# Kernel optimization log

Measured on AMD Instinct MI355X. Metric: run time of the kernel, lower is better.

## Reference

```python
import math
import jax
import jax.numpy as jnp
from jax import lax
import numpy as np


D_MODEL = 1024
BATCH = 8
SEQ = 4096
DEPTH = 2

CHUNK = 64
N_BRANCH = 4
BRANCH_W = 512
SGU_BLOCK = 128
SGU_GROUPS = 4
SGU_GW = BRANCH_W // SGU_GROUPS
LRU_W = BRANCH_W
LRU_HEADS = 8
LRU_HD = LRU_W // LRU_HEADS
LRU_CONV = 4
LRU_C = 8.0
GDN_HEADS = 4
GDN_DK = 128
GDN_DV = 128
GDN_CONV = 4
POOL_WINDOWS = (2, 4, 8, 16)
POOL_GROUPS = 4
POOL_GW = BRANCH_W // POOL_GROUPS
D_FF = 2816
EPS = 1e-6
IN_SIZES = (BRANCH_W, BRANCH_W, LRU_W, LRU_W, GDN_HEADS * GDN_DK, GDN_HEADS * GDN_DK,
            GDN_HEADS * GDN_DV, GDN_HEADS * GDN_DV, GDN_HEADS, GDN_HEADS, BRANCH_W,
            N_BRANCH * D_MODEL)
P_IN = sum(IN_SIZES)


F32 = jnp.float32


def rms_norm(x, g):
    xf = x.astype(F32)
    y = xf * lax.rsqrt(jnp.mean(xf * xf, axis=-1, keepdims=True) + EPS)
    return (y * g.astype(F32)).astype(x.dtype)


def swiglu(h, wg, wu, wd):
    a = jnp.einsum('bsd,df->bsf', h, wg)
    b = jnp.einsum('bsd,df->bsf', h, wu)
    return jnp.einsum('bsf,fd->bsd', jax.nn.silu(a) * b, wd)


def causal_dwconv(x, w):
    K = w.shape[0]
    S = x.shape[1]
    xp = jnp.pad(x, ((0, 0), (K - 1, 0), (0, 0)))
    y = xp[:, 0:S] * w[0]
    for k in range(1, K):
        y = y + xp[:, k:k + S] * w[k]
    return y


def l2norm(t):
    return t * lax.rsqrt(jnp.sum(t * t, axis=-1, keepdims=True) + EPS)


def sgu_mixer(u, v, ln_g, ln_b, w_s, b_s):
    B, S, _ = u.shape
    u = jax.nn.gelu(u)
    vf = jax.nn.gelu(v).astype(F32)
    mu = jnp.mean(vf, axis=-1, keepdims=True)
    var = jnp.mean(jnp.square(vf - mu), axis=-1, keepdims=True)
    vn = (vf - mu) * lax.rsqrt(var + EPS) * ln_g.astype(F32) + ln_b.astype(F32)
    n = S // SGU_BLOCK
    vb = vn.reshape(B, n, SGU_BLOCK, SGU_GROUPS, SGU_GW)
    pos_chunk = jnp.arange(SGU_BLOCK) // CHUNK
    mask = pos_chunk[:, None] >= pos_chunk[None, :]
    w = jnp.where(mask[None], w_s.astype(F32), 0.0)
    mixed = jnp.einsum('gij,bnjgc->bnigc', w, vb) + b_s.astype(F32).T[None, None, :, :, None]
    return u * mixed.reshape(B, S, BRANCH_W).astype(u.dtype)


def rglru_mixer(xb, gate, conv_w, conv_b, wa, ba, wx, bx, lam):
    B, S, _ = xb.shape
    xc = (causal_dwconv(xb, conv_w) + conv_b).astype(F32)
    xh = xc.reshape(B, S, LRU_HEADS, LRU_HD)
    r = jax.nn.sigmoid(jnp.einsum('bshi,hij->bshj', xh, wa.astype(F32)).reshape(B, S, LRU_W) + ba.astype(F32))
    i = jax.nn.sigmoid(jnp.einsum('bshi,hij->bshj', xh, wx.astype(F32)).reshape(B, S, LRU_W) + bx.astype(F32))
    log_a = -LRU_C * r * jax.nn.softplus(-lam.astype(F32))
    a = jnp.exp(log_a)
    mult = jnp.sqrt(-jnp.expm1(2.0 * log_a))
    b = mult * (i * xc)

    def combine(left, right):
        a1, b1 = left
        a2, b2 = right
        return a1 * a2, a2 * b1 + b2

    _, h = lax.associative_scan(combine, (a, b), axis=1)
    return (h * jax.nn.gelu(gate.astype(F32))).astype(xb.dtype)


def gated_deltanet_mixer(q, k, v, z, beta_pre, alpha_pre, conv_w, a_log, dt_bias, norm_g):
    B, S, _ = q.shape
    H, C = GDN_HEADS, CHUNK
    n = S // C
    qkv = jax.nn.silu(causal_dwconv(jnp.concatenate([q, k, v], axis=-1), conv_w)).astype(F32)
    q, k, v = jnp.split(qkv, [H * GDN_DK, 2 * H * GDN_DK], axis=-1)
    q = l2norm(q.reshape(B, S, H, GDN_DK)) * (GDN_DK ** -0.5)
    k = l2norm(k.reshape(B, S, H, GDN_DK))
    v = v.reshape(B, S, H, GDN_DV)
    beta = jax.nn.sigmoid(beta_pre.astype(F32))
    g = -jnp.exp(a_log.astype(F32)) * jax.nn.softplus(alpha_pre.astype(F32) + dt_bias.astype(F32))

    def chunks(t):
        t = t.reshape((B, n, C, H) + t.shape[3:])
        return jnp.moveaxis(t, 3, 1)

    qc, kc, vc = chunks(q), chunks(k), chunks(v)
    bc, gc = chunks(beta), chunks(g)
    gcum = jnp.cumsum(gc, axis=-1)
    idx = jnp.arange(C)
    incl = idx[:, None] >= idx[None, :]
    strict = idx[:, None] > idx[None, :]
    decay = jnp.exp(jnp.where(incl, gcum[..., :, None] - gcum[..., None, :], -jnp.inf))
    kb = kc * bc[..., None]
    a_mat = jnp.where(strict, jnp.einsum('bhnid,bhnjd->bhnij', kb, kc) * decay, 0.0)
    eye = jnp.eye(C, dtype=F32)
    t_mat = lax.linalg.triangular_solve(eye + a_mat, jnp.broadcast_to(eye, a_mat.shape),
                                        left_side=True, lower=True, unit_diagonal=True)
    u = jnp.einsum('bhnij,bhnjd->bhnid', t_mat, vc * bc[..., None])
    w = jnp.einsum('bhnij,bhnjd->bhnid', t_mat, kb * jnp.exp(gcum)[..., None])
    attn = jnp.where(incl, jnp.einsum('bhnid,bhnjd->bhnij', qc, kc) * decay, 0.0)

    def step(state, inp):
        q_i, k_i, u_i, w_i, g_i, attn_i = inp
        v_new = u_i - jnp.einsum('bhcd,bhde->bhce', w_i, state)
        o = (jnp.einsum('bhcd,bhde->bhce', q_i * jnp.exp(g_i)[..., None], state)
             + jnp.einsum('bhij,bhje->bhie', attn_i, v_new))
        g_last = g_i[..., -1]
        state = (state * jnp.exp(g_last)[..., None, None]
                 + jnp.einsum('bhcd,bhce->bhde', k_i * jnp.exp(g_last[..., None] - g_i)[..., None], v_new))
        return state, o

    xs = tuple(jnp.moveaxis(t, 2, 0) for t in (qc, kc, u, w, gcum, attn))
    state0 = jnp.zeros((B, H, GDN_DK, GDN_DV), F32)
    _, o = lax.scan(step, state0, xs)
    o = jnp.transpose(o, (1, 0, 3, 2, 4)).reshape(B, S, H, GDN_DV)
    o = o * lax.rsqrt(jnp.mean(o * o, axis=-1, keepdims=True) + EPS) * norm_g.astype(F32)
    o = o * jax.nn.silu(z.astype(F32).reshape(B, S, H, GDN_DV))
    return o.reshape(B, S, H * GDN_DV).astype(z.dtype)


def pool_mixer(xd, w_pool, scale):
    B, S, _ = xd.shape
    xf = xd.astype(F32).reshape(B, S, POOL_GROUPS, POOL_GW)
    cs = jnp.cumsum(xf, axis=1)
    t = jnp.arange(S)
    outs = []
    for gi, win in enumerate(POOL_WINDOWS):
        c = cs[:, :, gi]
        prev = jnp.pad(c, ((0, 0), (win, 0), (0, 0)))[:, :S]
        cnt = jnp.minimum(t + 1, win).astype(F32)[None, :, None]
        outs.append((c - prev) / cnt - xf[:, :, gi])
    pooled = jnp.stack(outs, axis=2)
    y = jnp.einsum('bsgc,gcd->bsgd', pooled, w_pool.astype(F32)).reshape(B, S, BRANCH_W)
    return (y * scale.astype(F32)).astype(xd.dtype)


def setup_inputs(seed: int = 0) -> dict:
    key = jax.random.key(seed)
    ks = iter(jax.random.split(key, 40))
    L, D = DEPTH, D_MODEL

    def nrm(shape, scale):
        return jax.random.normal(next(ks), shape, F32) * scale

    def gain(shape):
        return 1.0 + 0.02 * jax.random.normal(next(ks), shape, F32)

    x = jax.random.normal(next(ks), (BATCH, SEQ, D), F32)
    ff1_norm = gain((L, D))
    ff1_wg = nrm((L, D, D_FF), D ** -0.5)
    ff1_wu = nrm((L, D, D_FF), D ** -0.5)
    ff1_wd = nrm((L, D_FF, D), D_FF ** -0.5)
    mix_norm = gain((L, D))
    w_in = nrm((L, D, P_IN), D ** -0.5)
    sgu_ln_g = gain((L, BRANCH_W))
    sgu_ln_b = nrm((L, BRANCH_W), 0.02)
    sgu_w = nrm((L, SGU_GROUPS, SGU_BLOCK, SGU_BLOCK), 0.5 * SGU_BLOCK ** -0.5)
    sgu_b = 1.0 + nrm((L, SGU_GROUPS, SGU_BLOCK), 0.1)
    lru_conv_w = nrm((L, LRU_CONV, LRU_W), LRU_CONV ** -0.5)
    lru_conv_b = nrm((L, LRU_W), 0.02)
    lru_wa = nrm((L, LRU_HEADS, LRU_HD, LRU_HD), LRU_HD ** -0.5)
    lru_ba = nrm((L, LRU_W), 0.02)
    lru_wx = nrm((L, LRU_HEADS, LRU_HD, LRU_HD), LRU_HD ** -0.5)
    lru_bx = nrm((L, LRU_W), 0.02)
    a_c = jax.random.uniform(next(ks), (L, LRU_W), F32, minval=0.9, maxval=0.999)
    a_base = a_c ** (1.0 / LRU_C)
    lru_lambda = jnp.log(a_base) - jnp.log1p(-a_base)
    gdn_conv_w = nrm((L, GDN_CONV, GDN_HEADS * (2 * GDN_DK + GDN_DV)), GDN_CONV ** -0.5)
    gdn_a_log = jnp.log(jax.random.uniform(next(ks), (L, GDN_HEADS), F32, minval=1.0, maxval=16.0))
    lo, hi = math.log(1e-3), math.log(1e-1)
    dt = jnp.exp(jax.random.uniform(next(ks), (L, GDN_HEADS), F32) * (hi - lo) + lo)
    gdn_dt_bias = dt + jnp.log(-jnp.expm1(-dt))
    gdn_norm_g = gain((L, GDN_DV))
    pool_w = nrm((L, POOL_GROUPS, POOL_GW, POOL_GW), POOL_GW ** -0.5)
    pool_scale = 1.0 + nrm((L, BRANCH_W), 0.1)
    w_branch = nrm((L, N_BRANCH, BRANCH_W, D), BRANCH_W ** -0.5)
    w_out = nrm((L, D, D), D ** -0.5)
    ff2_norm = gain((L, D))
    ff2_wg = nrm((L, D, D_FF), D ** -0.5)
    ff2_wu = nrm((L, D, D_FF), D ** -0.5)
    ff2_wd = nrm((L, D_FF, D), D_FF ** -0.5)
    final_norm = gain((D,))
    return {'x': x, 'ff1_norm': ff1_norm, 'ff1_wg': ff1_wg, 'ff1_wu': ff1_wu, 'ff1_wd': ff1_wd,
            'mix_norm': mix_norm, 'w_in': w_in, 'sgu_ln_g': sgu_ln_g, 'sgu_ln_b': sgu_ln_b,
            'sgu_w': sgu_w, 'sgu_b': sgu_b, 'lru_conv_w': lru_conv_w, 'lru_conv_b': lru_conv_b,
            'lru_wa': lru_wa, 'lru_ba': lru_ba, 'lru_wx': lru_wx, 'lru_bx': lru_bx,
            'lru_lambda': lru_lambda, 'gdn_conv_w': gdn_conv_w, 'gdn_a_log': gdn_a_log,
            'gdn_dt_bias': gdn_dt_bias, 'gdn_norm_g': gdn_norm_g, 'pool_w': pool_w,
            'pool_scale': pool_scale, 'w_branch': w_branch, 'w_out': w_out,
            'ff2_norm': ff2_norm, 'ff2_wg': ff2_wg, 'ff2_wu': ff2_wu, 'ff2_wd': ff2_wd,
            'final_norm': final_norm}


def reference(x, ff1_norm, ff1_wg, ff1_wu, ff1_wd, mix_norm, w_in, sgu_ln_g, sgu_ln_b,
              sgu_w, sgu_b, lru_conv_w, lru_conv_b, lru_wa, lru_ba, lru_wx, lru_bx,
              lru_lambda, gdn_conv_w, gdn_a_log, gdn_dt_bias, gdn_norm_g, pool_w,
              pool_scale, w_branch, w_out, ff2_norm, ff2_wg, ff2_wu, ff2_wd, final_norm):
    B, S, _ = x.shape
    split_at = np.cumsum(IN_SIZES)[:-1].tolist()
    for l in range(DEPTH):
        x = x + 0.5 * swiglu(rms_norm(x, ff1_norm[l]), ff1_wg[l], ff1_wu[l], ff1_wd[l])
        h = rms_norm(x, mix_norm[l])
        proj = jnp.einsum('bsd,dp->bsp', h, w_in[l])
        (a_u, a_v, b_x, b_g, c_q, c_k, c_v, c_z, c_beta, c_alpha, d_x,
         gate_pre) = jnp.split(proj, split_at, axis=-1)
        y_a = sgu_mixer(a_u, a_v, sgu_ln_g[l], sgu_ln_b[l], sgu_w[l], sgu_b[l])
        y_b = rglru_mixer(b_x, b_g, lru_conv_w[l], lru_conv_b[l], lru_wa[l], lru_ba[l],
                          lru_wx[l], lru_bx[l], lru_lambda[l])
        y_c = gated_deltanet_mixer(c_q, c_k, c_v, c_z, c_beta, c_alpha, gdn_conv_w[l],
                                   gdn_a_log[l], gdn_dt_bias[l], gdn_norm_g[l])
        y_d = pool_mixer(d_x, pool_w[l], pool_scale[l])
        ys = jnp.stack([y_a, y_b, y_c, y_d], axis=2)
        br = jnp.einsum('bsgc,gcd->bsgd', ys, w_branch[l])
        gates = jax.nn.sigmoid(gate_pre.astype(F32)).astype(x.dtype).reshape(B, S, N_BRANCH, D_MODEL)
        merged = jnp.sum(gates * br, axis=2)
# ... rest of the reference not shown
```

## Files before the change

### kernel.hip

```cpp
#include <hip/hip_runtime.h>
#include <hip/hip_cooperative_groups.h>
#include <cstdio>
namespace cg = cooperative_groups;

#ifndef MULTI_LAUNCH
#define MULTI_LAUNCH 0
#endif

#ifndef PH_MASK
#define PH_MASK 0xFFFFF
#endif
#define PHON(k) if constexpr ((PH_MASK >> (k)) & 1)
#define LAS __attribute__((address_space(3)))
typedef unsigned short bf16_t;
typedef short bf16x8 __attribute__((ext_vector_type(8)));
typedef short bf16x4 __attribute__((ext_vector_type(4)));
typedef float f32x4 __attribute__((ext_vector_type(4)));
typedef unsigned u32x4 __attribute__((ext_vector_type(4)));
typedef unsigned u32x2 __attribute__((ext_vector_type(2)));

constexpr int T = 32768, D = 1024, DFF = 2816, NSLAB = 2, TS = T / NSLAB, SEQ = 4096, PW = 8960, PIN = 8712;
constexpr int PC_AU = 0, PC_AV = 512, PC_BX = 1024, PC_BG = 1536, PC_CQ = 2048, PC_CK = 2560, PC_CV = 3072, PC_CZ = 3584, PC_DX = 4096, PC_GATE = 4608, PC_AB = 8704;
constexpr float EPS = 1e-6f;
constexpr int NTHR = 512;
// ... 728 lines not shown
#pragma unroll
        for (int ks = 0; ks < 4; ++ks) af[ks] = *(const LAS bf16x8*)(Xi + (it * 16 + fr) * 136 + ks * 32 + fq * 8);
        const int i = it * 16 + fr; const float gci = gc[i], bti = bt[i];
#pragma unroll
        for (int jt = 0; jt < 4; ++jt) {
            f32x4 acc = (f32x4){0.f, 0.f, 0.f, 0.f};
#pragma unroll
            for (int ks = 0; ks < 4; ++ks) { const bf16x8 bf = *(const LAS bf16x8*)(Kl + (jt * 16 + fr) * 136 + ks * 32 + fq * 8); acc = __builtin_amdgcn_mfma_f32_16x16x32_bf16(bf, af[ks], acc, 0, 0, 0); }
            float v[4];
#pragma unroll
            for (int jj = 0; jj < 4; ++jj) { const int j = jt * 16 + fq * 4 + jj; const float dec = (i >= j) ? __expf(gci - gc[j]) : 0.f;
                v[jj] = which ? acc[jj] * dec : ((i > j) ? bti * acc[jj] * dec : 0.f); }
            if (which) { u32x2 o; o.x = cvt_pk_bf16(v[0], v[1]); o.y = cvt_pk_bf16(v[2], v[3]); *(u32x2*)(GA + (size_t)(t0 + i) * 256 + hh * 64 + jt * 16 + fq * 4) = o; }
            else *(LAS f32x4*)(Am + i * 64 + jt * 16 + fq * 4) = (f32x4){v[0], v[1], v[2], v[3]};
        }
    }
    __syncthreads();
    {
        LAS bf16_t* KDT = Ql;
#pragma unroll
        for (int e = 0; e < 16; ++e) KDT[(d0 + e) * 68 + t] = f2bf(kdv[e]);
    }
    if (tid < 256) {
        float x[64];
        int lz; asm volatile("v_mov_b32 %0, 0" : "=v"(lz));
        const LAS float* Amz = Am + lz;
#pragma unroll
        for (int i = 0; i < 64; ++i) x[i] = 0.f;
#pragma unroll
        for (int i = 0; i < 64; ++i) {
            float s = RHS[i * 260 + tid], s1 = 0.f, s2 = 0.f, s3 = 0.f;
#pragma unroll
            for (int j4 = 0; j4 < (i + 3) / 4; ++j4) { const f32x4 a4 = *(const LAS f32x4*)(Amz + i * 64 + j4 * 4);
                s -= a4[0] * x[j4 * 4]; s1 -= a4[1] * x[j4 * 4 + 1]; s2 -= a4[2] * x[j4 * 4 + 2]; s3 -= a4[3] * x[j4 * 4 + 3]; }
            s = (s + s1) + (s2 + s3);
            x[i] = s; RHS[i * 260 + tid] = s;
        }
    }
    __syncthreads();
    {
        const int seg = tid & 7;
        const LAS float* xr = RHS + t * 260 + seg * 32;
        bf16_t* dst = ((seg < 4) ? GU : GW) + (size_t)(t0 + t) * 512 + hh * 128 + (seg & 3) * 32;
#pragma unroll
        for (int q = 0; q < 4; ++q) { const f32x4 a = *(const LAS f32x4*)(xr + q * 8), b = *(const LAS f32x4*)(xr + q * 8 + 4);
            u32x4 w; w.x = cvt_pk_bf16(a[0], a[1]); w.y = cvt_pk_bf16(a[2], a[3]); w.z = cvt_pk_bf16(b[0], b[1]); w.w = cvt_pk_bf16(b[2], b[3]); *(u32x4*)(dst + q * 8) = w; }
        const LAS bf16_t* kr = Ql + (2 * t + (seg >> 2)) * 68 + (seg & 3) * 16;
        const u32x2 k0 = *(const LAS u32x2*)kr, k1 = *(const LAS u32x2*)(kr + 4), k2 = *(const LAS u32x2*)(kr + 8), k3 = *(const LAS u32x2*)(kr + 12);
        bf16_t* kdst = GK + (size_t)(t0 + t) * 512 + hh * 128 + seg * 16;
        *(u32x4*)kdst = (u32x4){k0.x, k0.y, k1.x, k1.y}; *(u32x4*)(kdst + 8) = (u32x4){k2.x, k2.y, k3.x, k3.y};
    }
    __syncthreads();
}

template <int OFF> __device__ __forceinline__ void dsr64(u32x2& d, unsigned addr) { asm volatile("ds_read_b64 %0, %1 offset:%2" : "=v"(d) : "v"(addr), "n"(OFF)); }
__device__ __forceinline__ void lgkm_wait8(u32x2& a, u32x2& b, u32x2& c, u32x2& d, u32x2& e, u32x2& f, u32x2& g, u32x2& h) {
    asm volatile("s_waitcnt lgkmcnt(0)" : "+v"(a), "+v"(b), "+v"(c), "+v"(d), "+v"(e), "+v"(f), "+v"(g), "+v"(h)); }
template <int RS  , int NK, int NM> struct FragSet { u32x2 lo[NK][NM], hi[NK][NM]; };
__device__ __forceinline__ void gdn_scan(LAS unsigned char* lds, const unsigned char* ws, float* oraw, const float* edec, int chain) {
    const int tid = ltid(), wid = __builtin_amdgcn_readfirstlane(tid >> 6), lane = tid & 63, fr = lane & 15, fq = lane >> 4;
    const int bl = chain >> 5, hh = (chain >> 3) & 3, es = chain & 7, e0 = es * 16;
    constexpr int BUF = 64512, O_W = 0, O_Q = 17408, O_KT = 34816, O_AT = 53248, O_U = 62464, O_PS = 2 * BUF, O_PV = 2 * BUF + 4096;
    const unsigned rb = (unsigned)(bl * 64) * 64u;
    const bool stager = (wid >= 2);
    unsigned soff[11];
#pragma unroll
    for (int i = 0; i < 11; ++i) {
        const int blk = (wid - 2) + 6 * i;
        const int q = blk * 64 + lane;
        unsigned o = 0u;
        if (stager && blk < 63) {
            if (q < 1088) { const int row = q / 17, pc = min(q % 17, 15); o = (unsigned)(WS_GDW + ((size_t)(rb + row) * 512 + hh * 128 + pc * 8) * 2); }
            else if (q < 2176) { const int q2 = q - 1088, row = q2 / 17, pc = min(q2 % 17, 15); o = (unsigned)(WS_GDQ + ((size_t)(rb + row) * 512 + hh * 128 + pc * 8) * 2); }
            else if (q < 3328) { const int q2 = q - 2176, d = q2 / 9, pc = min(q2 % 9, 7); o = (unsigned)(WS_GDK + ((size_t)(rb + (d >> 1)) * 512 + hh * 128 + (d & 1) * 64 + pc * 8) * 2); }
            else if (q < 3904) { const int q2 = q - 3328, row = q2 / 9, pc = min(q2 % 9, 7); o = (unsigned)(WS_GDA + ((size_t)(rb + row) * 256 + hh * 64 + pc * 8) * 2); }
            else { const int q2 = q - 3904, row = q2 >> 1, pc = q2 & 1; o = (unsigned)(WS_GDU + ((size_t)(rb + row) * 512 + hh * 128 + e0 + pc * 8) * 2); }
        }
        soff[i] = o;
    }
#define SCAN_DMA(chunk, bufsel) do { _Pragma("unroll") for (int i = 0; i < 11; ++i) { const int blk = (wid - 2) + 6 * i; if (blk < 63) { \
        const unsigned stp = (blk >= 52 && blk < 61) ? 32768u : 65536u; \
        __builtin_amdgcn_global_load_lds((const unsigned*)(ws + soff[i] + (unsigned)(chunk) * stp), (LAS unsigned*)(lds + (bufsel) * BUF + blk * 1024), 16, 0, 0); } } } while (0)
    if (stager) { SCAN_DMA(0, 0); asm volatile("s_waitcnt vmcnt(0)" ::: "memory"); }
    if (wid == 1) {
#pragma unroll
        for (int kt = 0; kt < 4; ++kt) *(LAS u32x4*)(lds + O_PS + kt * 1024 + lane * 16) = (u32x4){0u, 0u, 0u, 0u};
    }
    const float dv = edec[bl * 256 + lane * 4 + hh];
    f32x4 Sacc[8];
#pragma unroll
    for (int d = 0; d < 8; ++d) Sacc[d] = (f32x4){0.f, 0.f, 0.f, 0.f};
    __syncthreads();
    for (int n = 0; n < 64; ++n) {
        const LAS unsigned char* B = lds + (n & 1) * BUF;
        const int t0 = (bl * 64 + n) * 64;
        f32x4 OS[4];
        bf16x8 vb[2];
        if (stager) { if (n + 1 < 64) SCAN_DMA(n + 1, (n + 1) & 1); }
        else if (wid == 0) {
            f32x4 WS[4];
            bf16x8 sb[4];
#pragma unroll
            for (int kt = 0; kt < 4; ++kt) { u32x4 w; w.x = cvt_pk_bf16(Sacc[2 * kt][0], Sacc[2 * kt][1]); w.y = cvt_pk_bf16(Sacc[2 * kt][2], Sacc[2 * kt][3]);
                w.z = cvt_pk_bf16(Sacc[2 * kt + 1][0], Sacc[2 * kt + 1][1]); w.w = cvt_pk_bf16(Sacc[2 * kt + 1][2], Sacc[2 * kt + 1][3]); sb[kt] = __builtin_bit_cast(bf16x8, w); }
#pragma unroll
            for (int m = 0; m < 4; ++m) WS[m] = (f32x4){0.f, 0.f, 0.f, 0.f};
            {
                u32x2 wlo[4][4], whi[4][4];
                const unsigned bw = (unsigned)(unsigned long)(B + O_W + (fr * 136 + fq * 4) * 2);
                dsr64<0>(wlo[0][0], bw); dsr64<32>(whi[0][0], bw);
                dsr64<4352>(wlo[0][1], bw); dsr64<4384>(whi[0][1], bw);
                dsr64<8704>(wlo[0][2], bw); dsr64<8736>(whi[0][2], bw);
                dsr64<13056>(wlo[0][3], bw); dsr64<13088>(whi[0][3], bw);
                dsr64<64>(wlo[1][0], bw); dsr64<96>(whi[1][0], bw);
                dsr64<4416>(wlo[1][1], bw); dsr64<4448>(whi[1][1], bw);
                dsr64<8768>(wlo[1][2], bw); dsr64<8800>(whi[1][2], bw);
                dsr64<13120>(wlo[1][3], bw); dsr64<13152>(whi[1][3], bw);
                dsr64<128>(wlo[2][0], bw); dsr64<160>(whi[2][0], bw);
                dsr64<4480>(wlo[2][1], bw); dsr64<4512>(whi[2][1], bw);
                dsr64<8832>(wlo[2][2], bw); dsr64<8864>(whi[2][2], bw);
                dsr64<13184>(wlo[2][3], bw); dsr64<13216>(whi[2][3], bw);
                dsr64<192>(wlo[3][0], bw); dsr64<224>(whi[3][0], bw);
                dsr64<4544>(wlo[3][1], bw); dsr64<4576>(whi[3][1], bw);
                dsr64<8896>(wlo[3][2], bw); dsr64<8928>(whi[3][2], bw);
                dsr64<13248>(wlo[3][3], bw); dsr64<13280>(whi[3][3], bw);
                lgkm_wait8(wlo[0][0], wlo[0][1], wlo[0][2], wlo[0][3], wlo[1][0], wlo[1][1], wlo[1][2], wlo[1][3]);
                lgkm_wait8(wlo[2][0], wlo[2][1], wlo[2][2], wlo[2][3], wlo[3][0], wlo[3][1], wlo[3][2], wlo[3][3]);
                lgkm_wait8(whi[0][0], whi[0][1], whi[0][2], whi[0][3], whi[1][0], whi[1][1], whi[1][2], whi[1][3]);
                lgkm_wait8(whi[2][0], whi[2][1], whi[2][2], whi[2][3], whi[3][0], whi[3][1], whi[3][2], whi[3][3]);
#pragma unroll
                for (int kt = 0; kt < 4; ++kt)
#pragma unroll
                    for (int m = 0; m < 4; ++m) WS[m] = __builtin_amdgcn_mfma_f32_16x16x32_bf16(__builtin_bit_cast(bf16x8, (u32x4){wlo[kt][m].x, wlo[kt][m].y, whi[kt][m].x, whi[kt][m].y}), sb[kt], WS[m], 0, 0, 0);
            }
#pragma unroll
            for (int m = 0; m < 4; ++m)
#pragma unroll
                for (int jj = 0; jj < 4; ++jj) WS[m][jj] = bf2f(*(const LAS bf16_t*)(B + O_U + ((m * 16 + fq * 4 + jj) * 16 + fr) * 2)) - WS[m][jj];
#pragma unroll
            for (int kc = 0; kc < 2; ++kc) { u32x4 w; w.x = cvt_pk_bf16(WS[2 * kc][0], WS[2 * kc][1]); w.y = cvt_pk_bf16(WS[2 * kc][2], WS[2 * kc][3]);
                w.z = cvt_pk_bf16(WS[2 * kc + 1][0], WS[2 * kc + 1][1]); w.w = cvt_pk_bf16(WS[2 * kc + 1][2], WS[2 * kc + 1][3]); vb[kc] = __builtin_bit_cast(bf16x8, w);
                *(LAS u32x4*)(lds + O_PV + kc * 1024 + lane * 16) = w; }
        } else if (wid == 1) {
#pragma unroll
            for (int m = 0; m < 4; ++m) OS[m] = (f32x4){0.f, 0.f, 0.f, 0.f};
            {
                u32x2 qlo[4][4], qhi[4][4]; bf16x8 sbr[4];
#pragma unroll
                for (int kt = 0; kt < 4; ++kt) sbr[kt] = *(const LAS bf16x8*)(lds + O_PS + kt * 1024 + lane * 16);
                const unsigned bq = (unsigned)(unsigned long)(B + O_Q + (fr * 136 + fq * 4) * 2);
                dsr64<0>(qlo[0][0], bq); dsr64<32>(qhi[0][0], bq);
                dsr64<4352>(qlo[0][1], bq); dsr64<4384>(qhi[0][1], bq);
                dsr64<8704>(qlo[0][2], bq); dsr64<8736>(qhi[0][2], bq);
                dsr64<13056>(qlo[0][3], bq); dsr64<13088>(qhi[0][3], bq);
                dsr64<64>(qlo[1][0], bq); dsr64<96>(qhi[1][0], bq);
                dsr64<4416>(qlo[1][1], bq); dsr64<4448>(qhi[1][1], bq);
                dsr64<8768>(qlo[1][2], bq); dsr64<8800>(qhi[1][2], bq);
                dsr64<13120>(qlo[1][3], bq); dsr64<13152>(qhi[1][3], bq);
                dsr64<128>(qlo[2][0], bq); dsr64<160>(qhi[2][0], bq);
                dsr64<4480>(qlo[2][1], bq); dsr64<4512>(qhi[2][1], bq);
                dsr64<8832>(qlo[2][2], bq); dsr64<8864>(qhi[2][2], bq);
                dsr64<13184>(qlo[2][3], bq); dsr64<13216>(qhi[2][3], bq);
                dsr64<192>(qlo[3][0], bq); dsr64<224>(qhi[3][0], bq);
                dsr64<4544>(qlo[3][1], bq); dsr64<4576>(qhi[3][1], bq);
                dsr64<8896>(qlo[3][2], bq); dsr64<8928>(qhi[3][2], bq);
                dsr64<13248>(qlo[3][3], bq); dsr64<13280>(qhi[3][3], bq);
                lgkm_wait8(qlo[0][0], qlo[0][1], qlo[0][2], qlo[0][3], qlo[1][0], qlo[1][1], qlo[1][2], qlo[1][3]);
                lgkm_wait8(qlo[2][0], qlo[2][1], qlo[2][2], qlo[2][3], qlo[3][0], qlo[3][1], qlo[3][2], qlo[3][3]);
                lgkm_wait8(qhi[0][0], qhi[0][1], qhi[0][2], qhi[0][3], qhi[1][0], qhi[1][1], qhi[1][2], qhi[1][3]);
                lgkm_wait8(qhi[2][0], qhi[2][1], qhi[2][2], qhi[2][3], qhi[3][0], qhi[3][1], qhi[3][2], qhi[3][3]);
#pragma unroll
                for (int kt = 0; kt < 4; ++kt)
#pragma unroll
                    for (int m = 0; m < 4; ++m) OS[m] = __builtin_amdgcn_mfma_f32_16x16x32_bf16(__builtin_bit_cast(bf16x8, (u32x4){qlo[kt][m].x, qlo[kt][m].y, qhi[kt][m].x, qhi[kt][m].y}), sbr[kt], OS[m], 0, 0, 0);
            }
        }
        asm volatile("s_waitcnt lgkmcnt(0)" ::: "memory"); __builtin_amdgcn_s_barrier(); asm volatile("" ::: "memory");
        if (wid == 0) {
            const float dec = __shfl(dv, n);
#pragma unroll
            for (int d = 0; d < 8; ++d) Sacc[d] *= dec;
            {
                u32x2 klo[2][8], khi[2][8];
                const unsigned bk = (unsigned)(unsigned long)(B + O_KT + (fr * 72 + fq * 4) * 2);
                dsr64<0>(klo[0][0], bk); dsr64<32>(khi[0][0], bk);
                dsr64<2304>(klo[0][1], bk); dsr64<2336>(khi[0][1], bk);
                dsr64<4608>(klo[0][2], bk); dsr64<4640>(khi[0][2], bk);
                dsr64<6912>(klo[0][3], bk); dsr64<6944>(khi[0][3], bk);
                dsr64<9216>(klo[0][4], bk); dsr64<9248>(khi[0][4], bk);
                dsr64<11520>(klo[0][5], bk); dsr64<11552>(khi[0][5], bk);
                dsr64<13824>(klo[0][6], bk); dsr64<13856>(khi[0][6], bk);
                dsr64<16128>(klo[0][7], bk); dsr64<16160>(khi[0][7], bk);
                dsr64<64>(klo[1][0], bk); dsr64<96>(khi[1][0], bk);
                dsr64<2368>(klo[1][1], bk); dsr64<2400>(khi[1][1], bk);
                dsr64<4672>(klo[1][2], bk); dsr64<4704>(khi[1][2], bk);
                dsr64<6976>(klo[1][3], bk); dsr64<7008>(khi[1][3], bk);
                dsr64<9280>(klo[1][4], bk); dsr64<9312>(khi[1][4], bk);
                dsr64<11584>(klo[1][5], bk); dsr64<11616>(khi[1][5], bk);
                dsr64<13888>(klo[1][6], bk); dsr64<13920>(khi[1][6], bk);
                dsr64<16192>(klo[1][7], bk); dsr64<16224>(khi[1][7], bk);
                lgkm_wait8(klo[0][0], klo[0][1], klo[0][2], klo[0][3], klo[0][4], klo[0][5], klo[0][6], klo[0][7]);
                lgkm_wait8(klo[1][0], klo[1][1], klo[1][2], klo[1][3], klo[1][4], klo[1][5], klo[1][6], klo[1][7]);
                lgkm_wait8(khi[0][0], khi[0][1], khi[0][2], khi[0][3], khi[0][4], khi[0][5], khi[0][6], khi[0][7]);
                lgkm_wait8(khi[1][0], khi[1][1], khi[1][2], khi[1][3], khi[1][4], khi[1][5], khi[1][6], khi[1][7]);
#pragma unroll
                for (int kc = 0; kc < 2; ++kc)
#pragma unroll
                    for (int d = 0; d < 8; ++d) Sacc[d] = __builtin_amdgcn_mfma_f32_16x16x32_bf16(__builtin_bit_cast(bf16x8, (u32x4){klo[kc][d].x, klo[kc][d].y, khi[kc][d].x, khi[kc][d].y}), vb[kc], Sacc[d], 0, 0, 0);
            }
#pragma unroll
            for (int kt = 0; kt < 4; ++kt) { u32x4 w; w.x = cvt_pk_bf16(Sacc[2 * kt][0], Sacc[2 * kt][1]); w.y = cvt_pk_bf16(Sacc[2 * kt][2], Sacc[2 * kt][3]);
                w.z = cvt_pk_bf16(Sacc[2 * kt + 1][0], Sacc[2 * kt + 1][1]); w.w = cvt_pk_bf16(Sacc[2 * kt + 1][2], Sacc[2 * kt + 1][3]);
                *(LAS u32x4*)(lds + O_PS + kt * 1024 + lane * 16) = w; }
        } else if (wid == 1) {
            {
                u32x2 alo[2][4], ahi[2][4]; bf16x8 vbr[2];
#pragma unroll
                for (int kc = 0; kc < 2; ++kc) vbr[kc] = *(const LAS bf16x8*)(lds + O_PV + kc * 1024 + lane * 16);
                const unsigned ba = (unsigned)(unsigned long)(B + O_AT + (fr * 72 + fq * 4) * 2);
                dsr64<0>(alo[0][0], ba); dsr64<32>(ahi[0][0], ba);
                dsr64<2304>(alo[0][1], ba); dsr64<2336>(ahi[0][1], ba);
                dsr64<4608>(alo[0][2], ba); dsr64<4640>(ahi[0][2], ba);
                dsr64<6912>(alo[0][3], ba); dsr64<6944>(ahi[0][3], ba);
                dsr64<64>(alo[1][0], ba); dsr64<96>(ahi[1][0], ba);
                dsr64<2368>(alo[1][1], ba); dsr64<2400>(ahi[1][1], ba);
                dsr64<4672>(alo[1][2], ba); dsr64<4704>(ahi[1][2], ba);
                dsr64<6976>(alo[1][3], ba); dsr64<7008>(ahi[1][3], ba);
                lgkm_wait8(alo[0][0], alo[0][1], alo[0][2], alo[0][3], alo[1][0], alo[1][1], alo[1][2], alo[1][3]);
                lgkm_wait8(ahi[0][0], ahi[0][1], ahi[0][2], ahi[0][3], ahi[1][0], ahi[1][1], ahi[1][2], ahi[1][3]);
#pragma unroll
                for (int kc = 0; kc < 2; ++kc)
#pragma unroll
                    for (int m = 0; m < 4; ++m) OS[m] = __builtin_amdgcn_mfma_f32_16x16x32_bf16(__builtin_bit_cast(bf16x8, (u32x4){alo[kc][m].x, alo[kc][m].y, ahi[kc][m].x, ahi[kc][m].y}), vbr[kc], OS[m], 0, 0, 0);
            }
            float* op = oraw + (size_t)(t0 + fq * 4) * 512 + hh * 128 + e0 + fr;
#pragma unroll
            for (int m = 0; m < 4; ++m)
#pragma unroll
                for (int jj = 0; jj < 4; ++jj) op[(size_t)(m * 16 + jj) * 512] = OS[m][jj];
        } else if (stager) {
            asm volatile("s_waitcnt vmcnt(0)" ::: "memory");
        }
        __syncthreads();
    }
#undef SCAN_DMA
}
__device__ __forceinline__ void gdn_out(const Params& p, int l, const float* oraw, const bf16_t* proj, bf16_t* yc) {
    const int tid = ltid(), sub = tid & 15;
    const float* ng = p.in[zz() + 21] + l * 128 + sub * 8;
    const f32x4 g0 = *(const f32x4*)ng, g1 = *(const f32x4*)(ng + 4);
    for (int rowi = lbid() * 32 + (tid >> 4); rowi < TS * 4; rowi += lgdim() * 32) {
        const int t = rowi >> 2, hh = rowi & 3;
        const float* op = oraw + (size_t)t * 512 + hh * 128 + sub * 8;
        const f32x4 o0 = *(const f32x4*)op, o1 = *(const f32x4*)(op + 4);
        float ss = (o0[0] * o0[0] + o0[1] * o0[1]) + (o0[2] * o0[2] + o0[3] * o0[3]) + (o1[0] * o1[0] + o1[1] * o1[1]) + (o1[2] * o1[2] + o1[3] * o1[3]);
        ss += __shfl_xor(ss, 1); ss += __shfl_xor(ss, 2); ss += __shfl_xor(ss, 4); ss += __shfl_xor(ss, 8);
        const float rs = rsqrtf(ss * (1.0f / 128.0f) + EPS);
        const u32x4 z = *(const u32x4*)(proj + (size_t)t * PW + PC_CZ + hh * 128 + sub * 8);
        u32x4 w;
        w.x = cvt_pk_bf16(o0[0] * rs * g0[0] * siluf_(lo_bf(z.x)), o0[1] * rs * g0[1] * siluf_(hi_bf(z.x)));
        w.y = cvt_pk_bf16(o0[2] * rs * g0[2] * siluf_(lo_bf(z.y)), o0[3] * rs * g0[3] * siluf_(hi_bf(z.y)));
        w.z = cvt_pk_bf16(o1[0] * rs * g1[0] * siluf_(lo_bf(z.z)), o1[1] * rs * g1[1] * siluf_(hi_bf(z.z)));
        w.w = cvt_pk_bf16(o1[2] * rs * g1[2] * siluf_(lo_bf(z.w)), o1[3] * rs * g1[3] * siluf_(hi_bf(z.w)));
        *(u32x4*)(yc + (size_t)t * 512 + hh * 128 + sub * 8) = w;
    }
}

constexpr int PH_PER_LAYER = 22, N_PHASES = 2 * PH_PER_LAYER + 1;

__device__ __forceinline__ void run_phase(LAS unsigned char* lds, const Params& p, int ph) {
    unsigned char* ws = lptr(p.ws);
    bf16_t* hbuf = (bf16_t*)(ws + WS_H);
    bf16_t* act = (bf16_t*)(ws + WS_PROJ);
    bf16_t* proj = (bf16_t*)(ws + WS_PROJ);
    bf16_t* hslab = hbuf;
    bf16_t* merged = hbuf + (size_t)TS * D;
    float* oraw = (float*)(ws + WS_H);
    bf16_t* ys = (bf16_t*)(ws + WS_YS);
    float* AB = (float*)(ws + WS_AB);
    bf16_t* halo = (bf16_t*)(ws + WS_HALO);
    float* Aend = (float*)(ws + WS_AEND); float* Hend = (float*)(ws + WS_HEND); float* carry = (float*)(ws + WS_CARRY); float* edec = (float*)(ws + WS_EDEC);
    const bf16_t* waxt = (const bf16_t*)(ws + WS_WAXT); const bf16_t* pwt = (const bf16_t*)(ws + WS_PWT);
    const int G = lgdim(), c = lbid();
    if (ph == N_PHASES - 1) { PHON(0) rms_rows_f32_inplace(lptr(p.out), p.in[zz() + 30], T); return; }
    const int l = ph / PH_PER_LAYER, r = ph % PH_PER_LAYER;
    const float* xcur = (l == 0) ? p.in[zz() + 0] : lptr(p.out);
    if (r == 0) { PHON(1) convert_layer(lds, p, l); PHON(0) rms_rows_bf16(xcur, p.in[zz() + 1] + l * D, hbuf, T); return; }
    if (r == 1 || r == 20) { PHON(2) ph_gemm_swiglu(lds, hbuf, (const bf16_t*)(ws + (r == 1 ? WS_WGU1 : WS_WGU2)), act); return; }
    if (r == 2 || r == 21) { PHON(3) ph_gemm_resid(lds, act, (const bf16_t*)(ws + (r == 2 ? WS_WD1 : WS_WD2)), T, DFF, (r == 2) ? xcur : lptr(p.out), lptr(p.out), 0.5f); return; }
    if (r == 19) { rms_rows_bf16(lptr(p.out), p.in[zz() + 26] + l * D, hbuf, T); return; }
    const int slab = (r - 3) >> 3, q = (r - 3) & 7;
    float* xs = lptr(p.out) + (size_t)slab * TS * D;
    switch (q) {
    case 0: if (slab == 0) rms_rows_bf16(xs, p.in[zz() + 5] + l * D, hslab, TS); break;
    case 1: PHON(4) ph_gemm_proj(lds, hslab, (const bf16_t*)(ws + WS_WIN), proj, AB); break;
    case 2:
        PHON(7) for (int t = c; t < TS / 64; t += G) lru_tile(lds, p, l, proj, nullptr, waxt, Aend, Hend, carry, t, 0);
        if (G >= 256) { PHON(5) for (int t = c; t < (TS / 128) * 2; t += G) sgu_tile(lds, p, l, proj, ys, t); }
        break;
    case 3:
        PHON(8) for (int it = c; it < (TS / 64) * 4; it += G) gdn_prep(lds, p, l, proj, AB, (bf16_t*)(ws + WS_GDQ), (bf16_t*)(ws + WS_GDK), (bf16_t*)(ws + WS_GDU), (bf16_t*)(ws + WS_GDW), (bf16_t*)(ws + WS_GDA), edec, it);
        lru_carry(Aend, Hend, carry);
        break;
    case 4:
        PHON(9) if (c < 128 || G < 256) { for (int ch = c; ch < 128; ch += G) gdn_scan(lds, ws, oraw, edec, ch); }
        if (G >= 256 && c < 128) { PHON(6) for (int t = c; t < TS / 128; t += 128) pool_tile(lds, p, l, proj, ys + (size_t)3 * TS * 512, halo, pwt, t); }
        if (G >= 256) {
            if (c >= 128) {
                const int cc = c - 128, GG = G - 128;
                PHON(10) for (int t = cc; t < TS / 128; t += GG) lru_tile(lds, p, l, proj, ys + (size_t)TS * 512, waxt, Aend, Hend, carry, t, 1);
                PHON(5) for (int t = (TS / 128) * 2 + cc; t < (TS / 128) * 4; t += GG) sgu_tile(lds, p, l, proj, ys, t);
                PHON(6) for (int t = TS / 128 + cc; t < TS / 64; t += GG) pool_tile(lds, p, l, proj, ys + (size_t)3 * TS * 512, halo, pwt, t);
            }
        } else {
            for (int t = c; t < TS / 64; t += G) lru_tile(lds, p, l, proj, ys + (size_t)TS * 512, waxt, Aend, Hend, carry, t, 1);
            for (int t = c; t < (TS / 128) * 4; t += G) sgu_tile(lds, p, l, proj, ys, t);
            for (int t = c; t < TS / 64; t += G) pool_tile(lds, p, l, proj, ys + (size_t)3 * TS * 512, halo, pwt, t);
        }
        break;
    case 5: if (G >= 256) { for (int t = TS / 128 + c; t < TS / 64; t += G) lru_tile(lds, p, l, proj, ys + (size_t)TS * 512, waxt, Aend, Hend, carry, t, 1); }
        PHON(11) gdn_out(p, l, oraw, proj, ys + (size_t)2 * TS * 512); break;
    case 6: PHON(12) ph_gemm_branch(lds, ys, (const bf16_t*)(ws + WS_WB), proj, merged); break;
    default: PHON(13) ph_gemm_resid(lds, merged, (const bf16_t*)(ws + WS_WOUT), TS, D, xs, xs, 1.0f);
        if (slab == 0) rms_rows_bf16(lptr(p.out) + (size_t)TS * D, p.in[zz() + 5] + l * D, hslab, TS);
        break;
    }
}

extern __shared__ __attribute__((aligned(16))) unsigned char smem_dyn[];

#ifndef DUP_TYPE
#define DUP_TYPE -1
#endif
__device__ __forceinline__ int phase_type(int ph) {
    if (ph == N_PHASES - 1) return 12;
    const int r = ph % PH_PER_LAYER;
    if (r == 0) return 0; if (r == 1 || r == 20) return 1; if (r == 2 || r == 21) return 2; if (r == 19) return 11;
    const int q = (r - 3) & 7;
    return 3 + q;
}
__global__ void __launch_bounds__(NTHR) fwd_megakernel(Params p) {
    cg::grid_group grid = cg::this_grid();
    LAS unsigned char* lds = (LAS unsigned char*)smem_dyn;
    volatile LAS unsigned* st = (volatile LAS unsigned*)(lds + LDS_BYTES - 16);
    if (threadIdx.x == 0) { st[0] = 0u; st[1] = 0u; }
    __syncthreads();
    const XcdBarrier xb = xcd_barrier_post((unsigned*)(p.ws + WS_BAR), st);
    if (p.ph_hi < 0) grid.sync();
    for (int ph = p.ph_lo; ph < p.ph_hi; ++ph) {
        if (ph != N_PHASES - 1 && ph % PH_PER_LAYER == 11) continue;
        if (ph > p.ph_lo) xcd_barrier(xb);
        run_phase(lds, p, ph);
#if DUP_TYPE == 6
        if (phase_type(ph) == 6) { xcd_barrier(xb); run_phase(lds, p, ph - 2); xcd_barrier(xb); run_phase(lds, p, ph - 1); xcd_barrier(xb); run_phase(lds, p, ph); }
#elif DUP_TYPE >= 0
        if (phase_type(ph) == DUP_TYPE) { xcd_barrier(xb); run_phase(lds, p, ph); }
#endif
    }
}

extern "C" void kernel_launch(void* const* d_in, const int* in_sizes, int n_in, void* d_out, int out_size, void* d_ws, size_t ws_size, hipStream_t stream) {
    static int grid_blocks = 0;
    if (grid_blocks == 0) {
        if (n_in != 31 || out_size != T * D || ws_size < WS_END) { fprintf(stderr, "kernel_launch: unexpected shapes (n_in %d out %d ws %zu need %zu)\n", n_in, out_size, ws_size, (size_t)WS_END); grid_blocks = -1; return; }
        int dev = 0, cus = 0, per_cu = 0;
        hipGetDevice(&dev);
        hipDeviceGetAttribute(&cus, hipDeviceAttributeMultiprocessorCount, dev);
        if (hipFuncSetAttribute((const void*)fwd_megakernel, hipFuncAttributeMaxDynamicSharedMemorySize, LDS_BYTES) != hipSuccess) { fprintf(stderr, "kernel_launch: hipFuncSetAttribute failed\n"); grid_blocks = -1; return; }
        hipOccupancyMaxActiveBlocksPerMultiprocessor(&per_cu, (const void*)fwd_megakernel, NTHR, LDS_BYTES);
        if (per_cu < 1) { fprintf(stderr, "kernel_launch: occupancy query returned %d\n", per_cu); per_cu = 1; }
        grid_blocks = cus * per_cu;
    }
    if (grid_blocks < 0) return;
    Params p{};
    for (int i = 0; i < 31; ++i) p.in[i] = (const float*)d_in[i];
    p.out = (float*)d_out; p.ws = (unsigned char*)d_ws;
    hipMemsetAsync((unsigned char*)d_ws + WS_BAR, 0, 16384, stream);
    p.ph_lo = 0; p.ph_hi = N_PHASES;
    void* args[] = {&p};
    hipError_t e = hipLaunchCooperativeKernel((const void*)fwd_megakernel, dim3(grid_blocks), dim3(NTHR), args, LDS_BYTES, stream);
    if (e != hipSuccess) fprintf(stderr, "cooperative launch failed: %s (grid %d)\n", hipGetErrorString(e), grid_blocks);
}
```

Before: 6.236 ms.

## Replace static tile split in mixer phase with atomic work queue

In the mixer phase, the first 128 workgroups run the GDN scan and then join a dynamic queue. All workgroups pull LRU, SGU and pool tiles from a global atomic counter instead of using a fixed partition, and the LRU work previously spilled into the next phase now runs here. The goal is to balance load across workgroups and drop idle time at the phase barrier. It adds per-tile atomic and syncthreads overhead, relies on the memset barrier region to reset the counters, and now requires at least 256 co-resident workgroups.

```diff
diff --git a/kernel.hip b/kernel.hip
--- a/kernel.hip
+++ b/kernel.hip
@@ -1054,24 +1054,27 @@
         PHON(8) for (int it = c; it < (TS / 64) * 4; it += G) gdn_prep(lds, p, l, proj, AB, (bf16_t*)(ws + WS_GDQ), (bf16_t*)(ws + WS_GDK), (bf16_t*)(ws + WS_GDU), (bf16_t*)(ws + WS_GDW), (bf16_t*)(ws + WS_GDA), edec, it);
         lru_carry(Aend, Hend, carry);
         break;
-    case 4:
-        PHON(9) if (c < 128 || G < 256) { for (int ch = c; ch < 128; ch += G) gdn_scan(lds, ws, oraw, edec, ch); }
-        if (G >= 256 && c < 128) { PHON(6) for (int t = c; t < TS / 128; t += 128) pool_tile(lds, p, l, proj, ys + (size_t)3 * TS * 512, halo, pwt, t); }
-        if (G >= 256) {
-            if (c >= 128) {
-                const int cc = c - 128, GG = G - 128;
-                PHON(10) for (int t = cc; t < TS / 128; t += GG) lru_tile(lds, p, l, proj, ys + (size_t)TS * 512, waxt, Aend, Hend, carry, t, 1);
-                PHON(5) for (int t = (TS / 128) * 2 + cc; t < (TS / 128) * 4; t += GG) sgu_tile(lds, p, l, proj, ys, t);
-                PHON(6) for (int t = TS / 128 + cc; t < TS / 64; t += GG) pool_tile(lds, p, l, proj, ys + (size_t)3 * TS * 512, halo, pwt, t);
-            }
-        } else {
-            for (int t = c; t < TS / 64; t += G) lru_tile(lds, p, l, proj, ys + (size_t)TS * 512, waxt, Aend, Hend, carry, t, 1);
-            for (int t = c; t < (TS / 128) * 4; t += G) sgu_tile(lds, p, l, proj, ys, t);
-            for (int t = c; t < TS / 64; t += G) pool_tile(lds, p, l, proj, ys + (size_t)3 * TS * 512, halo, pwt, t);
-        }
-        break;
-    case 5: if (G >= 256) { for (int t = TS / 128 + c; t < TS / 64; t += G) lru_tile(lds, p, l, proj, ys + (size_t)TS * 512, waxt, Aend, Hend, carry, t, 1); }
-        PHON(11) gdn_out(p, l, oraw, proj, ys + (size_t)2 * TS * 512); break;
+    case 4: {
+        if (c < 128) { PHON(9) gdn_scan(lds, ws, oraw, edec, c); }
+        unsigned* qc = (unsigned*)(ws + WS_BAR + 14336) + (l * 2 + slab) * 16;
+        volatile LAS unsigned* slot = (volatile LAS unsigned*)(lds + LDS_BYTES - 32);
+        const bool t0 = (ltid() == 0);
+        constexpr int NQ_LRU = TS / 64, NQ_SGU = (TS / 128) * 2, NQ_POOL = TS / 64, NQ = NQ_LRU + NQ_SGU + NQ_POOL;
+        unsigned nxt = 0u;
+        if (t0) nxt = __hip_atomic_fetch_add(qc, 1u, __ATOMIC_RELAXED, __HIP_MEMORY_SCOPE_AGENT);
+        for (;;) {
+            if (t0) *slot = nxt;
+            __syncthreads();
+            const int it = __builtin_amdgcn_readfirstlane((int)*slot);
+            __syncthreads();
+            if (it >= NQ) break;
+            if (t0) nxt = __hip_atomic_fetch_add(qc, 1u, __ATOMIC_RELAXED, __HIP_MEMORY_SCOPE_AGENT);
+            if (it < NQ_LRU) { PHON(10) lru_tile(lds, p, l, proj, ys + (size_t)TS * 512, waxt, Aend, Hend, carry, it, 1); }
+            else if (it < NQ_LRU + NQ_SGU) { PHON(5) sgu_tile(lds, p, l, proj, ys, (TS / 128) * 2 + (it - NQ_LRU)); }
+            else { PHON(6) pool_tile(lds, p, l, proj, ys + (size_t)3 * TS * 512, halo, pwt, it - NQ_LRU - NQ_SGU); }
+        }
+        } break;
+    case 5: PHON(11) gdn_out(p, l, oraw, proj, ys + (size_t)2 * TS * 512); break;
     case 6: PHON(12) ph_gemm_branch(lds, ys, (const bf16_t*)(ws + WS_WB), proj, merged); break;
     default: PHON(13) ph_gemm_resid(lds, merged, (const bf16_t*)(ws + WS_WOUT), TS, D, xs, xs, 1.0f);
         if (slab == 0) rms_rows_bf16(lptr(p.out) + (size_t)TS * D, p.in[zz() + 5] + l * D, hslab, TS);
@@ -1122,6 +1125,7 @@
         hipOccupancyMaxActiveBlocksPerMultiprocessor(&per_cu, (const void*)fwd_megakernel, NTHR, LDS_BYTES);
         if (per_cu < 1) { fprintf(stderr, "kernel_launch: occupancy query returned %d\n", per_cu); per_cu = 1; }
         grid_blocks = cus * per_cu;
+        if (grid_blocks < 256) { fprintf(stderr, "kernel_launch: the phase program needs >= 256 co-resident workgroups, got %d\n", grid_blocks); grid_blocks = -1; return; }
     }
     if (grid_blocks < 0) return;
     Params p{};
```

Result: no change. 6.192 ms, median of 2 (-0.7%).
